# Kernel tuning notes

Measured on AMD Instinct MI355X. Metric: run time of the kernel, lower is better.

Reference implementation:

```python
"""Hybrid decoder trunk: DEPTH layers of a parallel-head-group block plus a final RMSNorm.

Each layer:
  x = x + 1/2 * SwiGLU_a(RMSNorm(x))                      (macaron half-step FFN, before mixing)
  h = RMSNorm(x); z = h @ W_in                             (one combined input projection)
  z columns -> [MLA latents | MoBA q,k,v | SWA q,k,v]
  o = concat(MLA heads, MoBA heads, SWA heads) @ W_out      (one output projection)
  x = x + o
  x = x + 1/2 * SwiGLU_b(RMSNorm(x))                      (macaron half-step FFN, after mixing)
Output = RMSNorm(x).

Inputs:  x (BATCH, SEQ, D_MODEL) float32 plus per-layer parameters stacked on a leading DEPTH axis.
Output:  (BATCH, SEQ, D_MODEL).
All mixers are causal: position t reads positions <= t only.
"""
import jax, jax.numpy as jnp
from jax import lax
import numpy as np

D_MODEL = 2048
BATCH = 2
SEQ = 4096
DEPTH = 2

HEAD_DIM = 128
N_MLA_HEADS = 4
MLA_Q_LORA = 512
MLA_KV_LORA = 256
MLA_NOPE_DIM = 128
MLA_ROPE_DIM = 64
MLA_V_DIM = 128
N_MOBA_HEADS = 4
MOBA_BLOCK = 256
MOBA_TOPK = 3
MOBA_Q_CHUNK = 64
N_SWA_HEADS = 8
N_SWA_KV_HEADS = 2
SWA_WINDOW = 128
ATTN_Q_BLOCK = 128
D_FF = 5632
ROPE_THETA = 10000.0
NORM_EPS = 1e-6

MIX_WIDTH = N_MLA_HEADS * MLA_V_DIM + N_MOBA_HEADS * HEAD_DIM + N_SWA_HEADS * HEAD_DIM
IN_SIZES = (
    MLA_Q_LORA,
    MLA_KV_LORA,
    MLA_ROPE_DIM,
    N_MOBA_HEADS * HEAD_DIM,
    N_MOBA_HEADS * HEAD_DIM,
    N_MOBA_HEADS * HEAD_DIM,
    N_SWA_HEADS * HEAD_DIM,
    N_SWA_KV_HEADS * HEAD_DIM,
    N_SWA_KV_HEADS * HEAD_DIM,
)
IN_WIDTH = sum(IN_SIZES)


def rmsnorm(x, g):
    xf = x.astype(jnp.float32)
    y = xf * lax.rsqrt(jnp.mean(xf * xf, axis=-1, keepdims=True) + NORM_EPS)
    return (y * g.astype(jnp.float32)).astype(x.dtype)


def apply_rope(x, theta):
    S, d = x.shape[1], x.shape[-1]
    half = d // 2
    inv_freq = 1.0 / (theta ** (jnp.arange(half, dtype=jnp.float32) * (2.0 / d)))
    ang = jnp.arange(S, dtype=jnp.float32)[:, None] * inv_freq[None, :]
    cos = jnp.cos(ang)[None, :, None, :]
    sin = jnp.sin(ang)[None, :, None, :]
    xf = x.astype(jnp.float32)
    x1, x2 = xf[..., :half], xf[..., half:]
    return jnp.concatenate([x1 * cos - x2 * sin, x2 * cos + x1 * sin], axis=-1).astype(x.dtype)


def swiglu(x, w_gate, w_up, w_down):
    return (jax.nn.silu(x @ w_gate) * (x @ w_up)) @ w_down


def split_columns(z):
    cuts = np.cumsum(np.array(IN_SIZES))[:-1].tolist()
    return jnp.split(z, cuts, axis=-1)


def causal_attention_blocked(q, k, v, scale):
    B, S, H, dq = q.shape
    nb = S // ATTN_Q_BLOCK
    qb = q.reshape(B, nb, ATTN_Q_BLOCK, H, dq).transpose(1, 0, 2, 3, 4)
    kpos = jnp.arange(S)

    def one_block(args):
        qblk, i = args
        qpos = i * ATTN_Q_BLOCK + jnp.arange(ATTN_Q_BLOCK)
        s = jnp.einsum('bqhd,bkhd->bhqk', qblk, k).astype(jnp.float32) * scale
        s = jnp.where(kpos[None, :] <= qpos[:, None], s, -jnp.inf)
        p = jax.nn.softmax(s, axis=-1).astype(v.dtype)
        return jnp.einsum('bhqk,bkhd->bqhd', p, v)

    out = lax.map(one_block, (qb, jnp.arange(nb)))
    return out.transpose(1, 0, 2, 3, 4).reshape(B, S, H, v.shape[-1])


def mla_mixer(c_q, c_kv, k_rope, q_norm, w_uq, kv_norm, w_ukv):
    B, S, _ = c_q.shape
    H = N_MLA_HEADS
    q = (rmsnorm(c_q, q_norm) @ w_uq).reshape(B, S, H, MLA_NOPE_DIM + MLA_ROPE_DIM)
    q_nope, q_pe = q[..., :MLA_NOPE_DIM], q[..., MLA_NOPE_DIM:]
    q_pe = apply_rope(q_pe, ROPE_THETA)
    kv = (rmsnorm(c_kv, kv_norm) @ w_ukv).reshape(B, S, H, MLA_NOPE_DIM + MLA_V_DIM)
    k_nope, v = kv[..., :MLA_NOPE_DIM], kv[..., MLA_NOPE_DIM:]
    k_pe = apply_rope(k_rope[:, :, None, :], ROPE_THETA)
    k = jnp.concatenate([k_nope, jnp.broadcast_to(k_pe, (B, S, H, MLA_ROPE_DIM))], axis=-1)
    q = jnp.concatenate([q_nope, q_pe], axis=-1)
    o = causal_attention_blocked(q, k, v, (MLA_NOPE_DIM + MLA_ROPE_DIM) ** -0.5)
    return o.reshape(B, S, H * MLA_V_DIM)


def moba_attention(q, k, v):
    B, S, H, dh = q.shape
    Sp = -(-S // MOBA_BLOCK) * MOBA_BLOCK
    pad = Sp - S
    if pad:
        widths = ((0, 0), (0, pad), (0, 0), (0, 0))
        q, k, v = jnp.pad(q, widths), jnp.pad(k, widths), jnp.pad(v, widths)
    nkb = Sp // MOBA_BLOCK
    nqc = Sp // MOBA_Q_CHUNK
    top = min(MOBA_TOPK, nkb - 1)
    scale = dh ** -0.5
    kb = k.transpose(0, 2, 1, 3).reshape(B, H, nkb, MOBA_BLOCK, dh)
    vb = v.transpose(0, 2, 1, 3).reshape(B, H, nkb, MOBA_BLOCK, dh)
    kbar = jnp.mean(kb.astype(jnp.float32), axis=3).astype(k.dtype)
    qc = q.transpose(0, 2, 1, 3).reshape(B, H, nqc, MOBA_Q_CHUNK, dh).transpose(2, 0, 1, 3, 4)
    b_idx = jnp.arange(B)[:, None, None, None]
    h_idx = jnp.arange(H)[None, :, None, None]
    blk_ids = jnp.arange(nkb)

    def one_chunk(args):
        qblk, c = args
        qpos = c * MOBA_Q_CHUNK + jnp.arange(MOBA_Q_CHUNK)
        own = qpos[0] // MOBA_BLOCK
        k_own = lax.dynamic_index_in_dim(kb, own, axis=2, keepdims=False)
        v_own = lax.dynamic_index_in_dim(vb, own, axis=2, keepdims=False)
        s_own = jnp.einsum('bhqd,bhkd->bhqk', qblk, k_own).astype(jnp.float32) * scale
        kpos_own = own * MOBA_BLOCK + jnp.arange(MOBA_BLOCK)
        s_own = jnp.where(kpos_own[None, :] <= qpos[:, None], s_own, -jnp.inf)
        if top == 0:
            p = jax.nn.softmax(s_own, axis=-1).astype(v.dtype)
            return jnp.einsum('bhqk,bhkd->bhqd', p, v_own)
        gate = jnp.einsum('bhqd,bhnd->bhqn', qblk, kbar).astype(jnp.float32)
        gate = jnp.where(blk_ids < own, gate, -jnp.inf)
        _, sel = lax.top_k(gate, top)
        sel_valid = sel < own
        k_sel = kb[b_idx, h_idx, sel]
        v_sel = vb[b_idx, h_idx, sel]
        s_sel = jnp.einsum('bhqd,bhqjkd->bhqjk', qblk, k_sel).astype(jnp.float32) * scale
        s_sel = jnp.where(sel_valid[..., None], s_sel, -jnp.inf)
        s_sel = s_sel.reshape(B, H, MOBA_Q_CHUNK, top * MOBA_BLOCK)
        p = jax.nn.softmax(jnp.concatenate([s_sel, s_own], axis=-1), axis=-1).astype(v.dtype)
        p_sel = p[..., :top * MOBA_BLOCK].reshape(B, H, MOBA_Q_CHUNK, top, MOBA_BLOCK)
        p_own = p[..., top * MOBA_BLOCK:]
        return (jnp.einsum('bhqjk,bhqjkd->bhqd', p_sel, v_sel)
                + jnp.einsum('bhqk,bhkd->bhqd', p_own, v_own))

    out = lax.map(one_chunk, (qc, jnp.arange(nqc)))
    out = out.transpose(1, 0, 3, 2, 4).reshape(B, Sp, H * dh)
    return out[:, :S]


def swa_attention(q, k, v, sinks):
    B, S, Hq, dh = q.shape
    Hkv = k.shape[2]
    G = Hq // Hkv
    W = SWA_WINDOW
    nb = S // W
    scale = dh ** -0.5
    qb = q.reshape(B, nb, W, Hkv, G, dh)
    kb = k.reshape(B, nb, W, Hkv, dh)
    vb = v.reshape(B, nb, W, Hkv, dh)
    blk_pad = ((0, 0), (1, 0), (0, 0), (0, 0), (0, 0))
    kk = jnp.concatenate([jnp.pad(kb, blk_pad)[:, :-1], kb], axis=2)
    vv = jnp.concatenate([jnp.pad(vb, blk_pad)[:, :-1], vb], axis=2)
    s = jnp.einsum('bnqhgd,bnkhd->bhgnqk', qb, kk).astype(jnp.float32) * scale
    qpos = jnp.arange(nb)[:, None] * W + jnp.arange(W)[None, :]
    kpos = jnp.arange(nb)[:, None] * W - W + jnp.arange(2 * W)[None, :]
    rel = qpos[:, :, None] - kpos[:, None, :]
    mask = (rel >= 0) & (rel < W) & (kpos[:, None, :] >= 0)
    s = jnp.where(mask, s, -jnp.inf)
    sink = jnp.broadcast_to(sinks.astype(jnp.float32).reshape(1, Hkv, G, 1, 1, 1), s.shape[:-1] + (1,))
    p = jax.nn.softmax(jnp.concatenate([s, sink], axis=-1), axis=-1)[..., :-1].astype(v.dtype)
    o = jnp.einsum('bhgnqk,bnkhd->bnqhgd', p, vv)
    return o.reshape(B, S, Hq * dh)


def setup_inputs(seed: int = 0) -> dict:
    key = jax.random.key(seed)
    ks = jax.random.split(key, 24)
    L = DEPTH

    def normal(k, shape, fan_in):
        return jax.random.normal(k, shape, jnp.float32) * (fan_in ** -0.5)

    def gain(k, shape):
        return 1.0 + 0.01 * jax.random.normal(k, shape, jnp.float32)

    return {
        'x': jax.random.normal(ks[0], (BATCH, SEQ, D_MODEL), jnp.float32),
        'ffn1_norm': gain(ks[1], (L, D_MODEL)),
        'ffn1_w_gate': normal(ks[2], (L, D_MODEL, D_FF), D_MODEL),
        'ffn1_w_up': normal(ks[3], (L, D_MODEL, D_FF), D_MODEL),
        'ffn1_w_down': normal(ks[4], (L, D_FF, D_MODEL), D_FF),
        'attn_norm': gain(ks[5], (L, D_MODEL)),
        'w_in': normal(ks[6], (L, D_MODEL, IN_WIDTH), D_MODEL),
        'mla_q_norm': gain(ks[7], (L, MLA_Q_LORA)),
        'mla_w_uq': normal(ks[8], (L, MLA_Q_LORA, N_MLA_HEADS * (MLA_NOPE_DIM + MLA_ROPE_DIM)), MLA_Q_LORA),
        'mla_kv_norm': gain(ks[9], (L, MLA_KV_LORA)),
        'mla_w_ukv': normal(ks[10], (L, MLA_KV_LORA, N_MLA_HEADS * (MLA_NOPE_DIM + MLA_V_DIM)), MLA_KV_LORA),
        'swa_sinks': 0.5 * jax.random.normal(ks[11], (L, N_SWA_HEADS), jnp.float32),
        'w_out': normal(ks[12], (L, MIX_WIDTH, D_MODEL), MIX_WIDTH),
        'ffn2_norm': gain(ks[13], (L, D_MODEL)),
        'ffn2_w_gate': normal(ks[14], (L, D_MODEL, D_FF), D_MODEL),
        'ffn2_w_up': normal(ks[15], (L, D_MODEL, D_FF), D_MODEL),
        'ffn2_w_down': normal(ks[16], (L, D_FF, D_MODEL), D_FF),
        'final_norm': gain(ks[17], (D_MODEL,)),
    }


def reference(x, ffn1_norm, ffn1_w_gate, ffn1_w_up, ffn1_w_down, attn_norm, w_in,
              mla_q_norm, mla_w_uq, mla_kv_norm, mla_w_ukv, swa_sinks, w_out,
              ffn2_norm, ffn2_w_gate, ffn2_w_up, ffn2_w_down, final_norm):
    B, S, _ = x.shape
    for l in range(DEPTH):
        x = x + 0.5 * swiglu(rmsnorm(x, ffn1_norm[l]), ffn1_w_gate[l], ffn1_w_up[l], ffn1_w_down[l])

        h = rmsnorm(x, attn_norm[l])
        z = h @ w_in[l]
        c_q, c_kv, k_rope, mq, mk, mv, sq, sk, sv = split_columns(z)

        o_mla = mla_mixer(c_q, c_kv, k_rope, mla_q_norm[l], mla_w_uq[l], mla_kv_norm[l], mla_w_ukv[l])

        mq = apply_rope(mq.reshape(B, S, N_MOBA_HEADS, HEAD_DIM), ROPE_THETA)
        mk = apply_rope(mk.reshape(B, S, N_MOBA_HEADS, HEAD_DIM), ROPE_THETA)
        mv = mv.reshape(B, S, N_MOBA_HEADS, HEAD_DIM)
        o_moba = moba_attention(mq, mk, mv)

        sq = apply_rope(sq.reshape(B, S, N_SWA_HEADS, HEAD_DIM), ROPE_THETA)
        sk = apply_rope(sk.reshape(B, S, N_SWA_KV_HEADS, HEAD_DIM), ROPE_THETA)
        sv = sv.reshape(B, S, N_SWA_KV_HEADS, HEAD_DIM)
        o_swa = swa_attention(sq, sk, sv, swa_sinks[l])

        o = jnp.concatenate([o_mla, o_moba, o_swa], axis=-1)
        x = x + o @ w_out[l]

        x = x + 0.5 * swiglu(rmsnorm(x, ffn2_norm[l]), ffn2_w_gate[l], ffn2_w_up[l], ffn2_w_down[l])
    return rmsnorm(x, final_norm)
```

## Files before the change

kernel.hip:

```cpp
#include <hip/hip_runtime.h>
#include <hip/hip_cooperative_groups.h>
#include <cstdio>
#include <cstdint>
namespace cg = cooperative_groups;
#ifndef DUP_MASK
#define DUP_MASK 0
#endif

typedef unsigned short bf16_t;
typedef short bf16x8 __attribute__((ext_vector_type(8)));
typedef float f32x4 __attribute__((ext_vector_type(4)));
typedef float f32x16 __attribute__((ext_vector_type(16)));
typedef unsigned u32x4 __attribute__((ext_vector_type(4)));
typedef unsigned u32x2 __attribute__((ext_vector_type(2)));

constexpr int T = 8192, SEQ = 4096, D = 2048, DFF = 5632, NGU = 2 * DFF, NIN = 4096  , ZW = 3904;
constexpr int NTHREADS = 512;
constexpr float EPS = 1e-6f;
constexpr float LOG2E = 1.4426950408889634f;

constexpr size_t SZ_GU = (size_t)NGU * D * 2, SZ_DN = (size_t)D * DFF * 2, SZ_IN = (size_t)NIN * D * 2, SZ_UQ = 768 * 512 * 2,
                 SZ_UKV = 1024 * 256 * 2, SZ_WO = (size_t)D * D * 2;
constexpr size_t LW_GU1 = 0, LW_D1 = LW_GU1 + SZ_GU, LW_IN = LW_D1 + SZ_DN, LW_UQ = LW_IN + SZ_IN, LW_UKV = LW_UQ + SZ_UQ,
                 LW_WO = LW_UKV + SZ_UKV, LW_GU2 = LW_WO + SZ_WO, LW_D2 = LW_GU2 + SZ_GU, LW_SIZE = LW_D2 + SZ_DN;
// ... 91 lines not shown
        if (old + 1u == (gen + 1u) * nloc) {
            __builtin_amdgcn_fence(__ATOMIC_RELEASE, "agent");
            asm volatile("s_waitcnt vmcnt(0)" ::: "memory");
            const unsigned og = xb_add(&bar[XB_TOP], 1u);
            const unsigned tg = og / nx;
            if (og + 1u == (tg + 1u) * nx) xb_add(&bar[XB_TOPGEN], 1u);
            else XB_SPIN(xb_ld(&bar[XB_TOPGEN]) == tg, bar);
            __builtin_amdgcn_fence(__ATOMIC_ACQUIRE, "agent");
            xb_add(&bar[XB_XGEN(b.x)], 1u);
            asm volatile("s_waitcnt vmcnt(0)" ::: "memory");
        } else {
            XB_SPIN(xb_ld(&bar[XB_XGEN(b.x)]) == gen, bar);
            __builtin_amdgcn_fence(__ATOMIC_ACQUIRE, "agent");
            asm volatile("s_waitcnt vmcnt(0)" ::: "memory");
        }
    }
    __syncthreads();
}

constexpr int BM = 256, BK = 64, HALF = 128, NXCD = 8, WGM = 4, HT = HALF * BK;
constexpr int GEMM_LDS = 8 * HT * 2;

__device__ __forceinline__ int lds_byte(int r, int c) {
    int st = (r >> 4) * 2 + (c >> 5), rr = r & 15, cc = c & 31, ob = rr * 64 + cc * 2;
    return st * 1024 + (ob ^ (((ob >> 9) & 1) << 5));
}
__device__ __forceinline__ void stage_rc(int b, int& R, int& C) {
    int st = b / 1024, sb = b % 1024, swz = sb ^ (((sb >> 9) & 1) << 5);
    R = (st >> 1) * 16 + swz / 64; C = (st & 1) * 32 + (swz % 64) / 2;
}

#define LAS __attribute__((address_space(3)))
struct Unit { int pm, pn; };
__device__ __forceinline__ void tile_order(int L, int nM, int nN, int& pm, int& pn) {
    const int nwg = nM * nN; int wgid = L;
    { const int q = nwg / NXCD, r = nwg % NXCD, xcd = wgid % NXCD, off = wgid / NXCD; wgid = (xcd < r ? xcd * (q + 1) : r * (q + 1) + (xcd - r) * q) + off; }
    const int nig = WGM * nN, gid = wgid / nig, fm = gid * WGM, gsz = (nM - fm) < WGM ? (nM - fm) : WGM;
    pm = fm + ((wgid % nig) % gsz); pn = (wgid % nig) / gsz;
}
__device__ __forceinline__ bool unit_next(int i, int G, int c, int nM, int nN, Unit& u) {
    const long L = (long)i * G + c; if (c < 0 || L >= (long)nM * nN) return false;
    tile_order((int)L, nM, nN, u.pm, u.pn); return true;
}

constexpr int HTB = HALF * BK * 2;
template <class Epi>
__device__ __forceinline__ void gemm_run(LAS unsigned char* lds, const bf16_t* gA, const bf16_t* gBt, const int nM, const int nN, const int K, const int G, const int c, const Epi& E, const int tid_) {
    const int tid = tid_, wid = __builtin_amdgcn_readfirstlane(tid >> 6), lane = tid & 63, wr = wid >> 2, wc = wid & 3, fr = lane & 15, fq = lane >> 4;
    const int nt = K / BK;
    unsigned voffA[2];
#pragma unroll
    for (int i = 0; i < 2; ++i) { int R, C; stage_rc(tid * 16 + i * 8192, R, C); voffA[i] = (unsigned)(R * K + C) * 2u; }
    const size_t kstep = (size_t)(BK * 2);
    const size_t hstep = (size_t)HALF * K * 2;
    const size_t tstep = 2 * hstep;
    const unsigned ldsw = (unsigned)wid * 1024u;
    const int aoff = lds_byte(wr * 64 + fr, fq * 8), boff = lds_byte(wc * 32 + fr, fq * 8);
#define PG8_SA(b, h) (((b) * 2 + (h)) * HTB)
#define PG8_SB(b, h) ((4 + (b) * 2 + (h)) * HTB)
#define PG8_STAGE(bufoff, gbase) do { _Pragma("unroll") for (int _i = 0; _i < 2; ++_i) \
        __builtin_amdgcn_global_load_lds((const unsigned*)((const char*)(gbase) + voffA[_i]), (LAS unsigned*)(lds + (bufoff) + ldsw + _i * 8192), 16, 0, 0); } while (0)
#define PG8_LDA(dst, b, h) do { _Pragma("unroll") for (int m = 0; m < 4; ++m) _Pragma("unroll") for (int k = 0; k < 2; ++k) dst[m][k] = *(const LAS bf16x8*)(lds + PG8_SA(b, h) + aoff + m * 2048 + k * 1024); } while (0)
#define PG8_LDB(dst, b, h) do { _Pragma("unroll") for (int n = 0; n < 2; ++n) _Pragma("unroll") for (int k = 0; k < 2; ++k) dst[n][k] = *(const LAS bf16x8*)(lds + PG8_SB(b, h) + boff + n * 2048 + k * 1024); } while (0)
#define PG8_MMA(ai, bj, At, Bt) do { __builtin_amdgcn_s_setprio(1); _Pragma("unroll") for (int m = 0; m < 4; ++m) _Pragma("unroll") for (int n = 0; n < 2; ++n) _Pragma("unroll") for (int k = 0; k < 2; ++k) \
        acc[ai][bj][m][n] = __builtin_amdgcn_mfma_f32_16x16x32_bf16(Bt[n][k], At[m][k], acc[ai][bj][m][n], 0, 0, 0); __builtin_amdgcn_s_setprio(0); } while (0)
#define PG8_WAIT_V(n) asm volatile("s_waitcnt vmcnt(" #n ")" ::: "memory")
#define PG8_WAIT_L(n) asm volatile("s_waitcnt lgkmcnt(" #n ")" ::: "memory")
#define PG8_BAR __builtin_amdgcn_s_barrier()
#define PG8_SCHED __builtin_amdgcn_sched_barrier(0)
    Unit cur, nxt; int ui = 0;
    if (!unit_next(0, G, c, nM, nN, cur)) return;
    f32x4 acc[2][2][4][2];
#pragma unroll
    for (int a = 0; a < 2; ++a)
#pragma unroll
        for (int b = 0; b < 2; ++b)
#pragma unroll
            for (int m = 0; m < 4; ++m)
#pragma unroll
                for (int n = 0; n < 2; ++n) acc[a][b][m][n] = (f32x4){0.f, 0.f, 0.f, 0.f};
    bf16x8 At[4][2], B0[2][2], B1[2][2];
    const char* cA = (const char*)gA + (size_t)cur.pm * tstep; const char* cB = (const char*)gBt + (size_t)cur.pn * tstep;
    PG8_STAGE(PG8_SB(0, 0), cB); PG8_STAGE(PG8_SB(0, 1), cB + hstep); PG8_STAGE(PG8_SA(0, 0), cA); PG8_STAGE(PG8_SA(0, 1), cA + hstep);
    PG8_STAGE(PG8_SB(1, 0), cB + kstep); PG8_STAGE(PG8_SA(1, 0), cA + kstep); PG8_STAGE(PG8_SB(1, 1), cB + hstep + kstep);
    if (wr == 1) PG8_BAR;
    PG8_WAIT_V(8); PG8_BAR;
    PG8_WAIT_V(6); PG8_BAR;
    for (;;) {
        const bool has_next = unit_next(ui + 1, G, c, nM, nN, nxt);
        const char* nA = has_next ? (const char*)gA + (size_t)nxt.pm * tstep : cA; const char* nB = has_next ? (const char*)gBt + (size_t)nxt.pn * tstep : cB;
#pragma unroll 1
        for (int t = 0; t < nt; t += 2) {
            const bool last = (t == nt - 2);
            const char* a1 = cA + (size_t)(t + 1) * kstep;
            const char* a2 = last ? nA : cA + (size_t)(t + 2) * kstep; const char* b2 = last ? nB : cB + (size_t)(t + 2) * kstep;
            const char* a3 = a2 + kstep; const char* b3 = b2 + kstep;
            PG8_LDB(B0, 0, 0); PG8_LDB(B1, 0, 1); PG8_SCHED; PG8_LDA(At, 0, 0); PG8_STAGE(PG8_SA(1, 1), a1 + hstep);
            PG8_WAIT_V(8); PG8_WAIT_L(0); PG8_BAR; PG8_MMA(0, 0, At, B0); PG8_MMA(0, 1, At, B1); PG8_BAR; PG8_SCHED;
            PG8_LDA(At, 0, 1); PG8_STAGE(PG8_SB(0, 0), b2); PG8_STAGE(PG8_SB(0, 1), b2 + hstep); PG8_STAGE(PG8_SA(0, 0), a2);
            PG8_WAIT_V(8); PG8_WAIT_L(0); PG8_BAR; PG8_MMA(1, 0, At, B0); PG8_MMA(1, 1, At, B1); PG8_BAR; PG8_SCHED;
            PG8_LDB(B0, 1, 0); PG8_LDB(B1, 1, 1); PG8_SCHED; PG8_LDA(At, 1, 0); PG8_STAGE(PG8_SA(0, 1), a2 + hstep);
            PG8_WAIT_V(8); PG8_WAIT_L(0); PG8_BAR; PG8_MMA(0, 0, At, B0); PG8_MMA(0, 1, At, B1); PG8_BAR; PG8_SCHED;
            PG8_LDA(At, 1, 1); PG8_STAGE(PG8_SB(1, 0), b3); PG8_STAGE(PG8_SB(1, 1), b3 + hstep); PG8_STAGE(PG8_SA(1, 0), a3);
            PG8_WAIT_V(8); PG8_WAIT_L(0); PG8_BAR; PG8_MMA(1, 0, At, B0); PG8_MMA(1, 1, At, B1); PG8_BAR; PG8_SCHED;
        }
        if (wr == 0) PG8_BAR;
        E(acc, cur.pm * BM, cur.pn * BM, wr, wc, fr, fq);
        if (!has_next) break;
#pragma unroll
        for (int a = 0; a < 2; ++a)
#pragma unroll
            for (int b = 0; b < 2; ++b)
#pragma unroll
                for (int m = 0; m < 4; ++m)
#pragma unroll
                    for (int n = 0; n < 2; ++n) acc[a][b][m][n] = (f32x4){0.f, 0.f, 0.f, 0.f};
        cur = nxt; cA = nA; cB = nB; ++ui;
        if (wr == 1) PG8_BAR;
    }
    PG8_WAIT_V(0);
    PG8_BAR;
#undef PG8_SA
#undef PG8_SB
#undef PG8_STAGE
#undef PG8_LDA
#undef PG8_LDB
#undef PG8_MMA
}

struct GemmDesc {
    const bf16_t* A; const bf16_t* Bt; int nN; int K; int epi;
    const float* ssin; const float* xin; float* outf; bf16_t* outb; float* ssout; float scale; int ld; char* ws; int layer;
};
template <bool KB>
__device__ __forceinline__ void epi_rope128(const f32x4 (&acc)[2][2][4][2], const float* ssin, char* ws, bf16_t* dst, int ld, int dcol, int layer, int pn,
                                            int brow, int wr, int wc, int fr, int fq) {
                const float* r128 = (const float*)(ws + OFF_R128);
                const int hsel = wc >> 1, fb = (wc & 1) * 32 + fq * 4;
                f32x4 ks1[2], ks2[2];
#pragma unroll
                for (int n = 0; n < 2; ++n) { ks1[n] = (f32x4){0.f, 0.f, 0.f, 0.f}; ks2[n] = (f32x4){0.f, 0.f, 0.f, 0.f}; }
                float rs[8];
#pragma unroll
                for (int i8 = 0; i8 < 8; ++i8) rs[i8] = ssin[brow + (i8 >> 2) * HALF + wr * 64 + (i8 & 3) * 16 + fr];
                f32x4 tb[2][2][2];
                {
                    const int pos0 = (brow + wr * 64 + fr) & (SEQ - 1);
#pragma unroll
                    for (int n = 0; n < 2; ++n) { const float* tp = r128 + ((size_t)pos0 * 64 + fb + n * 16) * 2; tb[0][n][0] = *(const f32x4*)tp; tb[0][n][1] = *(const f32x4*)(tp + 4); }
                }
#pragma unroll
                for (int ai = 0; ai < 2; ++ai)
#pragma unroll
                    for (int m = 0; m < 4; ++m) {
                        const int it8 = ai * 4 + m, cur = it8 & 1;
                        const int row = brow + ai * HALF + wr * 64 + m * 16 + fr;
                        if (it8 < 7) {
                            const int nrow = brow + ((it8 + 1) >> 2) * HALF + wr * 64 + ((it8 + 1) & 3) * 16 + fr, npos = nrow & (SEQ - 1);
#pragma unroll
                            for (int n = 0; n < 2; ++n) { const float* tp = r128 + ((size_t)npos * 64 + fb + n * 16) * 2; tb[cur ^ 1][n][0] = *(const f32x4*)tp; tb[cur ^ 1][n][1] = *(const f32x4*)(tp + 4); }
                        }
                        const float r = rsqrtf(rs[it8] * (1.0f / D) + EPS);
#pragma unroll
                        for (int n = 0; n < 2; ++n) {
                            const int f0 = fb + n * 16;
                            const f32x4 ca = tb[cur][n][0], cb = tb[cur][n][1];
                            const f32x4 x1 = acc[ai][0][m][n] * r, x2 = acc[ai][1][m][n] * r;
                            f32x4 o1, o2;
                            o1[0] = x1[0] * ca[0] - x2[0] * ca[1]; o2[0] = x2[0] * ca[0] + x1[0] * ca[1];
// ... 200 lines not shown
        const bool second = r >= C5; if (second) r -= C5;
        const int nb = r % (NGU / 64), kb = r / (NGU / 64);
        ColGateUp cm{(second ? p->ffn2_wg : p->ffn1_wg) + (size_t)l * D * DFF, (second ? p->ffn2_wu : p->ffn1_wu) + (size_t)l * D * DFF};
        c.src = cm(nb * 64 + n4); c.ldw = DFF; c.gain = (second ? p->ffn2_norm : p->ffn1_norm) + l * D; c.dst = (bf16_t*)(lw + (second ? LW_GU2 : LW_GU1)); c.K = D; c.n0 = nb * 64; c.k0 = kb * 256;
    } else if (r < C1 || r >= C6) {
        const bool second = r >= C6; r -= second ? C6 : C0;
        const int nb = r % (D / 64), kb = r / (D / 64);
        c.src = (second ? p->ffn2_wd : p->ffn1_wd) + (size_t)l * DFF * D + nb * 64 + n4; c.ldw = D; c.dst = (bf16_t*)(lw + (second ? LW_D2 : LW_D1)); c.K = DFF; c.n0 = nb * 64; c.k0 = kb * 256;
    } else if (r < C2) {
        r -= C1; const int nb = r % (NIN / 64), kb = r / (NIN / 64);
        const int n = nb * 64 + n4;
        const int col = win_col(n);
        c.src = col >= 0 ? p->w_in + (size_t)l * D * ZW + col : nullptr; c.ldw = ZW; c.gain = p->attn_norm + l * D; c.dst = (bf16_t*)(lw + LW_IN); c.K = D; c.n0 = nb * 64; c.k0 = kb * 256;
    } else if (r < C3) {
        r -= C2; const int nb = r % (768 / 64), kb = r / (768 / 64);
        c.src = p->w_uq + (size_t)l * 512 * 768 + nb * 64 + n4; c.ldw = 768; c.gain = p->q_norm + l * 512; c.dst = (bf16_t*)(lw + LW_UQ); c.K = 512; c.n0 = nb * 64; c.k0 = kb * 256;
    } else if (r < C4) {
        r -= C3; const int nb = r % (1024 / 64), kb = r / (1024 / 64);
        c.src = p->w_ukv + (size_t)l * 256 * 1024 + nb * 64 + n4; c.ldw = 1024; c.gain = p->kv_norm + l * 256; c.dst = (bf16_t*)(lw + LW_UKV); c.K = 256; c.n0 = nb * 64; c.k0 = kb * 256;
    } else {
        r -= C4; const int nb = r % (D / 64), kb = r / (D / 64);
        c.src = p->w_out + (size_t)l * D * D + nb * 64 + n4; c.ldw = D; c.dst = (bf16_t*)(lw + LW_WO); c.K = D; c.n0 = nb * 64; c.k0 = kb * 256;
    }
}
constexpr int CVT_ITEMS = 2 * (2 * ((NGU / 64) * (D / 256)) + 2 * ((D / 64) * (DFF / 256)) + (NIN / 64) * (D / 256) + (768 / 64) * 2 + (1024 / 64) + (D / 64) * (D / 256));

#define CVT_LOAD(S, c_) do { _Pragma("unroll") for (int i = 0; i < 8; ++i) v##S[i] = (c_).src ? __builtin_nontemporal_load((const f32x4*)((c_).src + (size_t)((c_).k0 + kq + 32 * i) * (c_).ldw)) : (f32x4){0.f, 0.f, 0.f, 0.f}; } while (0)
#define CVT_EMIT(S, c_) do { \
        _Pragma("unroll") for (int i = 0; i < 8; ++i) { const int kl = kq + 32 * i; const float g = (c_).gain ? (c_).gain[(c_).k0 + kl] : 1.f; \
            float* tp = tile + kl * 65 + n4; tp[0] = v##S[i][0] * g; tp[1] = v##S[i][1] * g; tp[2] = v##S[i][2] * g; tp[3] = v##S[i][3] * g; } \
        __syncthreads(); \
        bf16_t* dst = (c_).dst; const int K = (c_).K, n0 = (c_).n0, k0 = (c_).k0; \
        if (itn < hi) { cvt_decode(p, itn, n4, (c_)); CVT_LOAD(S, c_); } \
        { const int kc_lo = t & 7, nl = t >> 3; \
          _Pragma("unroll") for (int i = 0; i < 4; ++i) { const int k8 = (kc_lo + 8 * i) * 8; float w[8]; \
            _Pragma("unroll") for (int j = 0; j < 8; ++j) w[j] = tile[(k8 + j) * 65 + nl]; \
            u32x4 o; o.x = cvt_pk_bf16(w[0], w[1]); o.y = cvt_pk_bf16(w[2], w[3]); o.z = cvt_pk_bf16(w[4], w[5]); o.w = cvt_pk_bf16(w[6], w[7]); \
            *(u32x4*)(dst + (size_t)(n0 + nl) * K + k0 + k8) = o; } } \
        __syncthreads(); } while (0)
__device__ __forceinline__ void cvt_range(PP p, float* tile, const int tid_, const int lo, const int hi, const int first, const int stride) {
    const int t = tid_, n4 = (t & 15) * 4, kq = t >> 4;
    f32x4 vA[8], vB[8];
    CvtItem cA, cB;
    int it = lo + first;
    if (it < hi) { cvt_decode(p, it, n4, cA); CVT_LOAD(A, cA); }
    if (it + stride < hi) { cvt_decode(p, it + stride, n4, cB); CVT_LOAD(B, cB); }
#pragma unroll 1
    for (; it < hi; it += 2 * stride) {
        { const int itn = it + 2 * stride; CVT_EMIT(A, cA); }
        if (it + stride < hi) { const int itn = it + 3 * stride; CVT_EMIT(B, cB); }
    }
}
#undef CVT_LOAD
#undef CVT_EMIT
__shared__ uint4 ctl_words;
constexpr int CVT_CH = 2;
__device__ __forceinline__ void cvt_dyn(PP p, float* tile, const int tid_, const int lo, const int hi, unsigned* ctr) {
    volatile XLAS unsigned* s_chunk_p = (volatile XLAS unsigned*)&ctl_words + 3;
    for (;;) {
        if (tid_ == 0) *s_chunk_p = atomicAdd(ctr, (unsigned)CVT_CH);
        __syncthreads();
        const int base = lo + (int)*s_chunk_p;
        __syncthreads();
        if (base >= hi) break;
        cvt_range(p, tile, tid_, base, base + CVT_CH < hi ? base + CVT_CH : hi, 0, 1);
    }
}

constexpr int NCONV = 16;
constexpr int CV_L = CVT_ITEMS / 2;
constexpr int CV_CG = 2400, CV_CA = 1400;
constexpr int cv_max(int a, int b) { return a > b ? a : b; }
constexpr int CV_E15 = CVT_ITEMS;
constexpr int CV_E13 = CVT_ITEMS - (D / 64) * (DFF / 256);
constexpr int CV_D_UQKV1 = CV_L + 2664, CV_D_GU1_1 = CV_L + 1408, CV_D_GU2_0 = 4328, CV_D_UQKV0 = 2664;
constexpr int CV_E9 = cv_max(CV_D_UQKV1, CV_E13 - CV_CA);
constexpr int CV_E7 = cv_max(CV_D_GU1_1, CV_E9 - CV_CG);
constexpr int CV_E5 = cv_max(CV_D_GU2_0, CV_E7 - CV_CG);
constexpr int CV_E1 = cv_max(CV_D_UQKV0, CV_E5 - CV_CA);
constexpr int CV_P0 = cv_max(1408, CV_E1 - CV_CG);
static_assert(CV_L == 5032 && CV_E13 - CV_E9 >= 0 && CV_E15 - CV_E13 == 704, "conversion schedule");

__device__ __forceinline__ void prep_phase(PP p, float* tile, const int tid_) {
    int tid_x = tid_; asm volatile("" : "+v"(tid_x));
    const int wid = tid_x >> 6, lane = tid_x & 63;
    float* ss = (float*)(p->ws + OFF_SS);
    bf16_t* xb = (bf16_t*)(p->ws + OFF_XB);
    for (int row = blockIdx.x * 8 + wid; row < T; row += gridDim.x * 16) {
        const int row2 = row + gridDim.x * 8;
        const bool has2 = row2 < T;
        f32x4 va[8], vb[8];
#pragma unroll
        for (int i = 0; i < 8; ++i) va[i] = *(const f32x4*)(p->x + (size_t)row * D + i * 256 + lane * 4);
#pragma unroll
        for (int i = 0; i < 8; ++i) vb[i] = has2 ? *(const f32x4*)(p->x + (size_t)row2 * D + i * 256 + lane * 4) : (f32x4){0.f, 0.f, 0.f, 0.f};
        float s = 0.f, s2 = 0.f;
#pragma unroll
        for (int i = 0; i < 8; ++i) {
            const f32x4 v = va[i];
            s += v[0] * v[0] + v[1] * v[1] + v[2] * v[2] + v[3] * v[3];
            u32x2 w; w.x = cvt_pk_bf16(v[0], v[1]); w.y = cvt_pk_bf16(v[2], v[3]);
            *(u32x2*)(xb + (size_t)row * D + i * 256 + lane * 4) = w;
        }
        if (has2) {
#pragma unroll
            for (int i = 0; i < 8; ++i) {
                const f32x4 v = vb[i];
                s2 += v[0] * v[0] + v[1] * v[1] + v[2] * v[2] + v[3] * v[3];
                u32x2 w; w.x = cvt_pk_bf16(v[0], v[1]); w.y = cvt_pk_bf16(v[2], v[3]);
                *(u32x2*)(xb + (size_t)row2 * D + i * 256 + lane * 4) = w;
            }
        }
#pragma unroll
        for (int o = 1; o < 64; o <<= 1) { s += __shfl_xor(s, o); s2 += __shfl_xor(s2, o); }
        if (lane == 0) { ss[row] = s; if (has2) ss[row2] = s2; }
    }
    for (int i = blockIdx.x * NTHREADS + tid_; i < 10 * T; i += gridDim.x * NTHREADS) ss[T + i] = 0.f;
    float* r128 = (float*)(p->ws + OFF_R128); float* r64 = (float*)(p->ws + OFF_R64);
    for (int i = blockIdx.x * NTHREADS + tid_; i < SEQ * 64; i += gridDim.x * NTHREADS) {
        const int pos = i >> 6, f = i & 63;
        const float inv = 1.0f / powf(10000.0f, (float)f * (2.0f / 128.0f));
        const float ang = (float)pos * inv;
        float cs, sn; sincos_rr(ang, cs, sn);
        r128[2 * i] = cs; r128[2 * i + 1] = sn;
    }
    for (int i = blockIdx.x * NTHREADS + tid_; i < SEQ * 32; i += gridDim.x * NTHREADS) {
        const int pos = i >> 5, f = i & 31;
        const float inv = 1.0f / powf(10000.0f, (float)f * (2.0f / 64.0f));
        const float ang = (float)pos * inv;
        float cs, sn; sincos_rr(ang, cs, sn);
        r64[2 * i] = cs; r64[2 * i + 1] = sn;
    }
}

__device__ __forceinline__ void post_phase(PP p, int layer, float* red, const int tid_) {
    const float* z = (const float*)(p->ws + OFF_U);
    const float* r128 = (const float*)(p->ws + OFF_R128); const float* r64 = (const float*)(p->ws + OFF_R64);
    bf16_t* cqn = (bf16_t*)(p->ws + OFF_CQN); bf16_t* ckvn = (bf16_t*)(p->ws + OFF_CKVN); bf16_t* kpe = (bf16_t*)(p->ws + OFF_KPE);
    bf16_t* mq = (bf16_t*)(p->ws + OFF_MQ); bf16_t* mk = (bf16_t*)(p->ws + OFF_MK); bf16_t* mv = (bf16_t*)(p->ws + OFF_MV);
    bf16_t* sq = (bf16_t*)(p->ws + OFF_SQ); bf16_t* sk = (bf16_t*)(p->ws + OFF_SK); bf16_t* sv = (bf16_t*)(p->ws + OFF_SV);
    bf16_t* kbar = (bf16_t*)(p->ws + OFF_KBAR);
    const int wid = tid_ >> 6, lane = tid_ & 63;
    constexpr int NU = 27;
    for (int it = blockIdx.x; it < 32 * NU; it += gridDim.x) {
        const int tb = it / NU, u = it % NU;
        const int row0 = tb * 256 + wid * 32;
        if (u == 0) {
            const float* g = p->q_norm + layer * 512;
            const f32x4 g0 = *(const f32x4*)(g + lane * 4), g1 = *(const f32x4*)(g + 256 + lane * 4);
            for (int rr = 0; rr < 32; ++rr) {
                const int row = row0 + rr; const float* zr = z + (size_t)row * NIN;
                const f32x4 a = *(const f32x4*)(zr + lane * 4), b = *(const f32x4*)(zr + 256 + lane * 4);
                float s = a[0] * a[0] + a[1] * a[1] + a[2] * a[2] + a[3] * a[3] + b[0] * b[0] + b[1] * b[1] + b[2] * b[2] + b[3] * b[3];
#pragma unroll
                for (int o = 1; o < 64; o <<= 1) s += __shfl_xor(s, o);
                const float r = rsqrtf(s * (1.0f / 512.0f) + EPS);
                u32x2 w0, w1;
                w0.x = cvt_pk_bf16(a[0] * r * g0[0], a[1] * r * g0[1]); w0.y = cvt_pk_bf16(a[2] * r * g0[2], a[3] * r * g0[3]);
                w1.x = cvt_pk_bf16(b[0] * r * g1[0], b[1] * r * g1[1]); w1.y = cvt_pk_bf16(b[2] * r * g1[2], b[3] * r * g1[3]);
                *(u32x2*)(cqn + (size_t)row * 512 + lane * 4) = w0; *(u32x2*)(cqn + (size_t)row * 512 + 256 + lane * 4) = w1;
            }
        } else if (u == 1) {
            const f32x4 g0 = *(const f32x4*)(p->kv_norm + layer * 256 + lane * 4);
            for (int rr = 0; rr < 32; ++rr) {
                const int row = row0 + rr; const float* zr = z + (size_t)row * NIN + 512;
                const f32x4 a = *(const f32x4*)(zr + lane * 4);
                float s = a[0] * a[0] + a[1] * a[1] + a[2] * a[2] + a[3] * a[3];
#pragma unroll
                for (int o = 1; o < 64; o <<= 1) s += __shfl_xor(s, o);
                const float r = rsqrtf(s * (1.0f / 256.0f) + EPS);
                u32x2 w0; w0.x = cvt_pk_bf16(a[0] * r * g0[0], a[1] * r * g0[1]); w0.y = cvt_pk_bf16(a[2] * r * g0[2], a[3] * r * g0[3]);
                *(u32x2*)(ckvn + (size_t)row * 256 + lane * 4) = w0;
            }
        } else if (u == 2) {
            for (int rr = 0; rr < 32; ++rr) {
                const int row = row0 + rr, pos = row & (SEQ - 1); const float* zr = z + (size_t)row * NIN + 768;
                const int f = lane & 31;
                const float x1 = zr[f], x2 = zr[f + 32];
                const float c = r64[(pos * 32 + f) * 2], s = r64[(pos * 32 + f) * 2 + 1];
                const float o = (lane < 32) ? (x1 * c - x2 * s) : (x2 * c + x1 * s);
                kpe[(size_t)row * 64 + lane] = cvt_bf16(o);
            }
        } else {
            int zc; bf16_t* dst; int ld; int dc; bool rope = true; bool isk = false; int hk = 0;
            if (u < 7) { const int h = u - 3; zc = 832 + h * 128; dst = mq; ld = 512; dc = h * 128; }
            else if (u < 11) { const int h = u - 7; zc = 1344 + h * 128; dst = mk; ld = 512; dc = h * 128; isk = true; hk = h; }
            else if (u < 15) { const int h = u - 11; zc = 1856 + h * 128; dst = mv; ld = 512; dc = h * 128; rope = false; }
            else if (u < 23) { const int h = u - 15; zc = 2368 + h * 128; dst = sq; ld = 1024; dc = h * 128; }
            else if (u < 25) { const int h = u - 23; zc = 3392 + h * 128; dst = sk; ld = 256; dc = h * 128; }
            else { const int h = u - 25; zc = 3648 + h * 128; dst = sv; ld = 256; dc = h * 128; rope = false; }
            float a1 = 0.f, a2 = 0.f;
            for (int rr = 0; rr < 32; ++rr) {
                const int row = row0 + rr, pos = row & (SEQ - 1); const float* zr = z + (size_t)row * NIN + zc;
                const float x1 = zr[lane], x2 = zr[lane + 64];
                float o1 = x1, o2 = x2;
                if (rope) {
                    const float c = r128[(pos * 64 + lane) * 2], s = r128[(pos * 64 + lane) * 2 + 1];
                    o1 = x1 * c - x2 * s; o2 = x2 * c + x1 * s;
// ... 191 lines not shown
            if (__builtin_amdgcn_ballot_w64(mx > m_old_) != 0) {
#pragma unroll
                for (int md = 0; md < 4; ++md) O[md] *= alpha;
            }
#pragma unroll
            for (int s2 = 0; s2 < 2; ++s2) {
                if (s2 == 0) {
#pragma unroll
                    for (int md = 0; md < 4; ++md) { vf[1][md][0] = *(const u32x2*)(vb0 + 16 + md * 32 * VLD); vf[1][md][1] = *(const u32x2*)(vb0 + 16 + md * 32 * VLD + 8); }
                }
                u32x4 pb;
                pb.x = cvt_pk_bf16(sacc[8 * s2 + 0], sacc[8 * s2 + 1]); pb.y = cvt_pk_bf16(sacc[8 * s2 + 2], sacc[8 * s2 + 3]);
                pb.z = cvt_pk_bf16(sacc[8 * s2 + 4], sacc[8 * s2 + 5]); pb.w = cvt_pk_bf16(sacc[8 * s2 + 6], sacc[8 * s2 + 7]);
                const bf16x8 bfrag = __builtin_bit_cast(bf16x8, pb);
                __builtin_amdgcn_sched_barrier(0);
#pragma unroll
                for (int md = 0; md < 4; ++md) {
                    u32x4 av; av.x = vf[s2][md][0].x; av.y = vf[s2][md][0].y; av.z = vf[s2][md][1].x; av.w = vf[s2][md][1].y;
                    O[md] = __builtin_amdgcn_mfma_f32_32x32x16_bf16(__builtin_bit_cast(bf16x8, av), bfrag, O[md], 0, 0, 0);
                }
                __builtin_amdgcn_sched_barrier(0);
            }
        }
        if (j < j_hi) A_LSTORE(A, buf ^ 1);
        __syncthreads();
    }
#undef A_GLOAD
#undef A_LSTORE
    __builtin_amdgcn_s_setprio(0);
    unsigned nxt_item = 0; if (tid_ == 0) nxt_item = atomicAdd(next_ctr, 1u);
    l_run += __shfl_xor(l_run, 32);
    float* mrg = (float*)lds;
    {
        float* mp = mrg + (size_t)((qg * 2 + kh) * 34) * 64 + lane;
        if (kh == 0) {
#pragma unroll
            for (int t2 = 0; t2 < 2; ++t2)
#pragma unroll
                for (int i = 0; i < 16; ++i) mp[(t2 * 16 + i) * 64] = O[2 + t2][i];
        } else {
#pragma unroll
            for (int t2 = 0; t2 < 2; ++t2)
#pragma unroll
                for (int i = 0; i < 16; ++i) mp[(t2 * 16 + i) * 64] = O[t2][i];
        }
        mp[32 * 64] = m_run; mp[33 * 64] = l_run;
    }
    __syncthreads();
    {
        const float* mp = mrg + (size_t)((qg * 2 + (kh ^ 1)) * 34) * 64 + lane;
        const float m1 = mp[32 * 64], l1 = mp[33 * 64];
        const float mt = fmaxf(m_run, m1);
        const float a0 = fast_exp2(m_run - mt), a1 = fast_exp2(m1 - mt);
        const float inv = 1.0f / (l_run * a0 + l1 * a1);
        bf16_t* orow = Op + (size_t)qpos * D;
#define A_MERGE(MD0) do { _Pragma("unroll") for (int t2 = 0; t2 < 2; ++t2) _Pragma("unroll") for (int g4 = 0; g4 < 4; ++g4) { float v[4]; \
            _Pragma("unroll") for (int j = 0; j < 4; ++j) v[j] = (O[(MD0) + t2][g4 * 4 + j] * a0 + mp[(t2 * 16 + g4 * 4 + j) * 64] * a1) * inv; \
            u32x2 w; w.x = cvt_pk_bf16(v[0], v[1]); w.y = cvt_pk_bf16(v[2], v[3]); \
            *(u32x2*)(orow + 32 * ((MD0) + t2) + 8 * g4 + 4 * hh) = w; } } while (0)
        if (kh == 0) A_MERGE(0); else A_MERGE(2);
#undef A_MERGE
    }
    if (tid_ == 0) *slot = nxt_item;
    __syncthreads();
}

__device__ __forceinline__ void attn_phase(PP p, int layer, char* lds, const int tid_) {
    unsigned* cnt = (unsigned*)(p->ws + OFF_CNT) + layer * 8;
    volatile XLAS unsigned* s_item_p = (volatile XLAS unsigned*)&ctl_words + 2;
    const int x0 = (int)(xb_xcc_id() & 7u);
    int k = 0;
    bool have = false;
    for (;;) {
        const int x = (x0 + k) & 7;
        if (!have) {
            if (tid_ == 0) *s_item_p = atomicAdd(cnt + x, 1u);
            __syncthreads();
        }
        const int idx = (int)*s_item_p;
        __syncthreads();
        if (idx >= 128) { have = false; if (++k == 8) break; continue; }
        int tid_i = tid_; asm volatile("" : "+v"(tid_i));
        if (idx < 64) {
            const int qt = 31 - (idx >> 1);
            if ((idx & 1) == 0) attn_item<192, 0>(p, layer, x >> 2, x & 3, qt, lds, tid_i, cnt + x, s_item_p);
            else attn_item<128, 1>(p, layer, x >> 2, x & 3, qt, lds, tid_i, cnt + x, s_item_p);
        } else {
            const int j = idx - 64, qt = 31 - (j >> 1), hs = 2 * x + (j & 1);
            attn_item<128, 2>(p, layer, hs >> 3, hs & 7, qt, lds, tid_i, cnt + x, s_item_p);
        }
        have = true;
    }
}

__device__ __forceinline__ void final_phase(PP p, const int tid_) {
    const float* x = (const float*)(p->ws + OFF_XRES); const float* ss = (const float*)(p->ws + OFF_SS) + 6 * T;
    const int wid = tid_ >> 6, lane = tid_ & 63;
    for (int row = blockIdx.x * 8 + wid; row < T; row += gridDim.x * 8) {
        const float r = rsqrtf(ss[row] * (1.0f / D) + EPS);
#pragma unroll
        for (int i = 0; i < 8; ++i) {
            const int cidx = i * 256 + lane * 4;
            const f32x4 v = *(const f32x4*)(x + (size_t)row * D + cidx), g = *(const f32x4*)(p->final_norm + cidx);
            *(f32x4*)(p->out + (size_t)row * D + cidx) = v * r * g;
        }
    }
}

extern __shared__ __attribute__((aligned(16))) char dyn_lds[];

__global__ void __launch_bounds__(NTHREADS) mega(Params p_arg) {
    cg::grid_group grid = cg::this_grid();
    if (threadIdx.x == 0) ctl_words = make_uint4(0u, 0u, 0u, 0u);
    __syncthreads();
    XcdBarrier xbar = xcd_barrier_post((unsigned*)(p_arg.ws + OFF_BAR), (volatile XLAS unsigned*)&ctl_words);
    if (p_arg.out == nullptr) grid.sync();
#pragma unroll 1
    for (int ph = ((DUP_MASK & 1) ? -1 : 0); ph < 18; ++ph) {
        PP p = (PP)__builtin_amdgcn_kernarg_segment_ptr();
        asm volatile("" : "+s"(p));
        int tid_ = threadIdx.x;
        asm volatile("" : "+v"(tid_));
        const int l = ph <= 0 ? 0 : (ph - 1) / 8, s = ph <= 0 ? -1 : (ph == 17 ? -2 : (ph - 1) % 8);
        const int ncv0 = (int)gridDim.x - NCONV;
        int cv_lo = 0, cv_hi = 0;
        if (s == -1) { cv_lo = 0; cv_hi = CV_P0; }
        else if (s == 0) { cv_lo = l == 0 ? CV_P0 : CV_E7; cv_hi = l == 0 ? CV_E1 : CV_E9; }
        else if (s == 4) { cv_lo = l == 0 ? CV_E1 : CV_E9; cv_hi = l == 0 ? CV_E5 : CV_E13; }
        else if (s == 6) { cv_lo = l == 0 ? CV_E5 : CV_E13; cv_hi = l == 0 ? CV_E7 : CV_E15; }
        const bool has_cv = (s == -1 || s == 0 || s == 4 || s == 6);
        const bool conv = (s == -1) || ((s == 0 || s == 4 || s == 6) && (int)blockIdx.x >= ncv0);
#pragma unroll 1
        for (int pass = 0; pass < 2; ++pass) {
        int tid_p = tid_; asm volatile("" : "+v"(tid_p));
        if (has_cv && ((pass == 0) == conv)) cvt_dyn(p, (float*)dyn_lds, tid_p, cv_lo, cv_hi, (unsigned*)(p->ws + OFF_CNT) + 33 + ph);
        if (pass == 1) break;
        if (ph <= 0) {
#ifndef NO_PREP
            prep_phase(p, (float*)dyn_lds, tid_);
#endif
        } else if (ph == 17) {
            final_phase(p, tid_);
        } else if (!conv) {
            if (s == 4) {
#ifndef NO_ATTN
                attn_phase(p, l, dyn_lds, tid_);
#endif
            } else {
                float* ss = (float*)(p->ws + OFF_SS);
                float* xres = (float*)(p->ws + OFF_XRES);
                bf16_t* xb = (bf16_t*)(p->ws + OFF_XB);
                bf16_t* act = (bf16_t*)(p->ws + OFF_U);
                const char* lw = p->ws + (size_t)l * LW_SIZE;
                GemmDesc d0{}, d1{};
                int n0 = 0, n1 = 0;
                if (s == 0 || s == 6) {
                    d0.A = xb; d0.Bt = (const bf16_t*)(lw + (s == 0 ? LW_GU1 : LW_GU2)); d0.nN = NGU / BM; d0.K = D; d0.epi = 0;
                    d0.ssin = ss + (3 * l + (s == 0 ? 0 : 2)) * T; d0.outb = act; n0 = 32 * (NGU / BM);
                } else if (s == 1 || s == 7) {
                    d0.A = act; d0.Bt = (const bf16_t*)(lw + (s == 1 ? LW_D1 : LW_D2)); d0.nN = D / BM; d0.K = DFF; d0.epi = 1;
                    d0.xin = (l == 0 && s == 1) ? p->x : xres; d0.outf = xres; d0.outb = xb; d0.ssout = ss + (3 * l + (s == 1 ? 1 : 3)) * T; d0.scale = 0.5f;
                    n0 = 32 * (D / BM);
                } else if (s == 2) {
                    d0.A = xb; d0.Bt = (const bf16_t*)(lw + LW_IN); d0.nN = NIN / BM; d0.K = D; d0.epi = 2;
                    d0.ssin = ss + (3 * l + 1) * T; d0.ws = p->ws; d0.layer = l; n0 = 32 * (NIN / BM);
                } else if (s == 3) {
                    d0.A = (const bf16_t*)(p->ws + OFF_CQN); d0.Bt = (const bf16_t*)(lw + LW_UQ); d0.nN = 3; d0.K = 512; d0.epi = 3;
                    d0.outb = (bf16_t*)(p->ws + OFF_QB); d0.ld = 768; d0.ssin = ss + (7 + 2 * l) * T; d0.scale = 1.0f / 512.0f; n0 = 96;
// ... 52 lines not shown
```

Measured before the change: 3.003 ms.

## Reorder attention work items, simplify prep row loop, reorder GEMM prologue waits

Three independent tweaks. The attention scheduler now uses a fixed lookup table that interleaves MLA and MoBA query tiles in a cost-balanced order, replacing strict alternation by tile index. The prep phase drops two-rows-per-wave batching in favour of one row per wave iteration. The GEMM prologue now waits on the first K-stage loads before issuing the second stage's loads, which changes how load latency overlaps with startup.

```diff
diff --git a/kernel.hip b/kernel.hip
--- a/kernel.hip
+++ b/kernel.hip
@@ -197,9 +197,9 @@
     bf16x8 At[4][2], B0[2][2], B1[2][2];
     const char* cA = (const char*)gA + (size_t)cur.pm * tstep; const char* cB = (const char*)gBt + (size_t)cur.pn * tstep;
     PG8_STAGE(PG8_SB(0, 0), cB); PG8_STAGE(PG8_SB(0, 1), cB + hstep); PG8_STAGE(PG8_SA(0, 0), cA); PG8_STAGE(PG8_SA(0, 1), cA + hstep);
+    if (wr == 1) PG8_BAR;
+    PG8_WAIT_V(2); PG8_BAR;
     PG8_STAGE(PG8_SB(1, 0), cB + kstep); PG8_STAGE(PG8_SA(1, 0), cA + kstep); PG8_STAGE(PG8_SB(1, 1), cB + hstep + kstep);
-    if (wr == 1) PG8_BAR;
-    PG8_WAIT_V(8); PG8_BAR;
     PG8_WAIT_V(6); PG8_BAR;
     for (;;) {
         const bool has_next = unit_next(ui + 1, G, c, nM, nN, nxt);
@@ -566,38 +566,22 @@
 static_assert(CV_L == 5032 && CV_E13 - CV_E9 >= 0 && CV_E15 - CV_E13 == 704, "conversion schedule");
 
 __device__ __forceinline__ void prep_phase(PP p, float* tile, const int tid_) {
-    int tid_x = tid_; asm volatile("" : "+v"(tid_x));
-    const int wid = tid_x >> 6, lane = tid_x & 63;
+    const int wid = tid_ >> 6, lane = tid_ & 63;
     float* ss = (float*)(p->ws + OFF_SS);
     bf16_t* xb = (bf16_t*)(p->ws + OFF_XB);
-    for (int row = blockIdx.x * 8 + wid; row < T; row += gridDim.x * 16) {
-        const int row2 = row + gridDim.x * 8;
-        const bool has2 = row2 < T;
-        f32x4 va[8], vb[8];
-#pragma unroll
-        for (int i = 0; i < 8; ++i) va[i] = *(const f32x4*)(p->x + (size_t)row * D + i * 256 + lane * 4);
-#pragma unroll
-        for (int i = 0; i < 8; ++i) vb[i] = has2 ? *(const f32x4*)(p->x + (size_t)row2 * D + i * 256 + lane * 4) : (f32x4){0.f, 0.f, 0.f, 0.f};
-        float s = 0.f, s2 = 0.f;
+    for (int row = blockIdx.x * 8 + wid; row < T; row += gridDim.x * 8) {
+        float s = 0.f;
 #pragma unroll
         for (int i = 0; i < 8; ++i) {
-            const f32x4 v = va[i];
+            const size_t o = (size_t)row * D + i * 256 + lane * 4;
+            const f32x4 v = *(const f32x4*)(p->x + o);
             s += v[0] * v[0] + v[1] * v[1] + v[2] * v[2] + v[3] * v[3];
             u32x2 w; w.x = cvt_pk_bf16(v[0], v[1]); w.y = cvt_pk_bf16(v[2], v[3]);
-            *(u32x2*)(xb + (size_t)row * D + i * 256 + lane * 4) = w;
-        }
-        if (has2) {
-#pragma unroll
-            for (int i = 0; i < 8; ++i) {
-                const f32x4 v = vb[i];
-                s2 += v[0] * v[0] + v[1] * v[1] + v[2] * v[2] + v[3] * v[3];
-                u32x2 w; w.x = cvt_pk_bf16(v[0], v[1]); w.y = cvt_pk_bf16(v[2], v[3]);
-                *(u32x2*)(xb + (size_t)row2 * D + i * 256 + lane * 4) = w;
-            }
-        }
-#pragma unroll
-        for (int o = 1; o < 64; o <<= 1) { s += __shfl_xor(s, o); s2 += __shfl_xor(s2, o); }
-        if (lane == 0) { ss[row] = s; if (has2) ss[row2] = s2; }
+            *(u32x2*)(xb + o) = w;
+        }
+#pragma unroll
+        for (int o = 1; o < 64; o <<= 1) s += __shfl_xor(s, o);
+        if (lane == 0) ss[row] = s;
     }
     for (int i = blockIdx.x * NTHREADS + tid_; i < 10 * T; i += gridDim.x * NTHREADS) ss[T + i] = 0.f;
     float* r128 = (float*)(p->ws + OFF_R128); float* r64 = (float*)(p->ws + OFF_R64);
@@ -955,8 +939,9 @@
         if (idx >= 128) { have = false; if (++k == 8) break; continue; }
         int tid_i = tid_; asm volatile("" : "+v"(tid_i));
         if (idx < 64) {
-            const int qt = 31 - (idx >> 1);
-            if ((idx & 1) == 0) attn_item<192, 0>(p, layer, x >> 2, x & 3, qt, lds, tid_i, cnt + x, s_item_p);
+            static constexpr unsigned char kOrder[64] = {31, 30, 29, 28, 27, 26, 25, 63, 62, 24, 61, 23, 60, 22, 59, 21, 58, 57, 20, 56, 19, 55, 18, 54, 17, 53, 52, 16, 51, 15, 50, 14, 49, 13, 48, 47, 12, 46, 11, 45, 10, 44, 9, 43, 42, 8, 41, 7, 40, 6, 39, 5, 38, 37, 4, 36, 3, 35, 2, 34, 1, 33, 32, 0};
+            const int e = kOrder[idx], qt = e & 31;
+            if ((e >> 5) == 0) attn_item<192, 0>(p, layer, x >> 2, x & 3, qt, lds, tid_i, cnt + x, s_item_p);
             else attn_item<128, 1>(p, layer, x >> 2, x & 3, qt, lds, tid_i, cnt + x, s_item_p);
         } else {
             const int j = idx - 64, qt = 31 - (j >> 1), hs = 2 * x + (j & 1);
```

Result: no change. 2.954 ms (median of 2 runs) (-1.6%).
